# Kernel optimization log

Hardware: AMD Instinct MI355X
Metric: run time of the kernel (lower is better)

## Reference

```python
"""Two layers of a hybrid causal decoder trunk with Hymba-style parallel head groups.

Each layer (x: (BATCH, SEQ, D_MODEL), conditioning c: (BATCH, D_MODEL)):
  1. macaron half-step SwiGLU FFN   x += 1/2 * gate1 * FFN1(adaLN1(RMSNorm(x)))
  2. parallel token mixing          x += gate2 * W_out [A | B | C](adaLN2(RMSNorm(x)) W_in)
       A: stick-breaking attention (4 heads x 64), no positional encoding, strictly causal
       B: LongNet dilated sliding-window attention (4 heads x 64), patterns (128,1),(512,4),(2048,16),
          QK-norm + rotary, patterns merged by their softmax denominators
       C: HGRN2 gated linear recurrence (4 heads, state 128 x 128), per-layer forget lower bound
  3. macaron half-step SwiGLU FFN   x += 1/2 * gate3 * FFN2(adaLN3(RMSNorm(x)))
adaLN: (shift, scale, gate) for the three sub-layers = SiLU(c) W_mod + b_mod.
Output: (BATCH, SEQ, D_MODEL).
"""
import jax, jax.numpy as jnp
from jax import lax

D_MODEL = 1024
BATCH = 2
SEQ = 16384
DEPTH = 2

HEAD_DIM = 64
SB_HEADS = 4
DIL_HEADS = 4
HGRN_HEADS = 4
HGRN_DK = 128
HGRN_DV = 128
SB_WIDTH = SB_HEADS * HEAD_DIM
DIL_WIDTH = DIL_HEADS * HEAD_DIM
HGRN_WIDTH = HGRN_HEADS * HGRN_DV
HGRN_KDIM = HGRN_HEADS * HGRN_DK
MIX_WIDTH = SB_WIDTH + DIL_WIDTH + HGRN_WIDTH
IN_SPLITS = (SB_WIDTH, SB_WIDTH, SB_WIDTH, DIL_WIDTH, DIL_WIDTH, DIL_WIDTH, HGRN_KDIM, HGRN_KDIM, HGRN_WIDTH, HGRN_WIDTH)
IN_WIDTH = 3 * SB_WIDTH + 3 * DIL_WIDTH + 2 * HGRN_KDIM + 2 * HGRN_WIDTH
D_FF = 2816
QBLK = 128
HGRN_CHUNK = 64
DIL_PATTERNS = ((128, 1), (512, 4), (2048, 16))
ROPE_THETA = 10000.0
EPS = 1e-6
LB_FLOOR = 1e-30
NEG_BIG = -1e30
N_MOD = 9
HALF_STEP = 0.5


def _rmsnorm(x):
    xf = x.astype(jnp.float32)
    return (xf * lax.rsqrt(jnp.mean(xf * xf, axis=-1, keepdims=True) + EPS)).astype(x.dtype)


def _split_heads(x, n_heads):
    b, s, w = x.shape
    return x.reshape(b, s, n_heads, w // n_heads).transpose(0, 2, 1, 3)


def _merge_heads(x):
    b, h, s, d = x.shape
    return x.transpose(0, 2, 1, 3).reshape(b, s, h * d)


def _rope(x):
    s, d = x.shape[2], x.shape[3]
    half = d // 2
    inv_freq = ROPE_THETA ** (-jnp.arange(half, dtype=jnp.float32) * 2.0 / d)
    ang = jnp.arange(s, dtype=jnp.float32)[:, None] * inv_freq[None, :]
    cos, sin = jnp.cos(ang), jnp.sin(ang)
    xf = x.astype(jnp.float32)
    x1, x2 = xf[..., :half], xf[..., half:]
    return jnp.concatenate([x1 * cos - x2 * sin, x2 * cos + x1 * sin], axis=-1).astype(x.dtype)


def _swiglu(h, w_gate, w_up, w_down):
    return (jax.nn.silu(h @ w_gate) * (h @ w_up)) @ w_down


def _stick_breaking(q, k, v):
    b, h, s, d = q.shape
    nb = s // QBLK
    qf = q.astype(jnp.float32) * (d ** -0.5)
    kf = k.astype(jnp.float32)
    vf = v.astype(jnp.float32)
    q_blocks = qf.reshape(b, h, nb, QBLK, d).transpose(2, 0, 1, 3, 4)
    starts = jnp.arange(nb, dtype=jnp.int32) * QBLK
    kpos = jnp.arange(s, dtype=jnp.int32)

    def block(args):
        qb, start = args
        z = jnp.einsum('bhqd,bhkd->bhqk', qb, kf)
        qpos = start + jnp.arange(QBLK, dtype=jnp.int32)
        causal = kpos[None, :] < qpos[:, None]
        log_not_beta = jnp.where(causal, jax.nn.log_sigmoid(-z), 0.0)
        tail = lax.cumsum(log_not_beta, axis=3, reverse=True) - log_not_beta
        log_w = jnp.where(causal, jax.nn.log_sigmoid(z) + tail, NEG_BIG)
        w = jnp.exp(log_w)
        return jnp.einsum('bhqk,bhkd->bhqd', w, vf)

    out = lax.map(block, (q_blocks, starts))
    return out.transpose(1, 2, 0, 3, 4).reshape(b, h, s, d)


def _dilated_partial(q, k, v, window, dilation):
    b, h, s, d = q.shape
    steps = window // dilation
    sub_len = -(-s // (QBLK * dilation)) * QBLK
    pad = sub_len * dilation - s
    nb = sub_len // QBLK

    def to_residue(x):
        x = jnp.pad(x.astype(jnp.float32), ((0, 0), (0, 0), (0, pad), (0, 0)))
        x = x.reshape(b, h, sub_len, dilation, d).transpose(0, 1, 3, 2, 4)
        return x.reshape(b, h, dilation, nb, QBLK, d)

    qr, kr, vr = to_residue(q), to_residue(k), to_residue(v)

    def with_prev_block(x):
        prev = jnp.pad(x, ((0, 0), (0, 0), (0, 0), (1, 0), (0, 0), (0, 0)))[:, :, :, :-1]
        return jnp.concatenate([prev, x], axis=4)

    kw, vw = with_prev_block(kr), with_prev_block(vr)
    scores = jnp.einsum('bhrnqd,bhrnkd->bhrnqk', qr, kw)
    a_idx = jnp.arange(QBLK)[:, None]
    k_idx = jnp.arange(2 * QBLK)[None, :]
    dist = a_idx + QBLK - k_idx
    band = (dist >= 0) & (dist <= steps)
    valid = band[None] & ((jnp.arange(nb)[:, None, None] > 0) | (k_idx[None] >= QBLK))
    scores = jnp.where(valid, scores, NEG_BIG)
    mx = jnp.max(scores, axis=-1)
    p = jnp.where(valid, jnp.exp(scores - mx[..., None]), 0.0)
    den = jnp.sum(p, axis=-1)
    num = jnp.einsum('bhrnqk,bhrnkd->bhrnqd', p, vw)

    def back(x):
        x = x.reshape((b, h, dilation, sub_len) + x.shape[5:])
        perm = (0, 1, 3, 2) + tuple(range(4, x.ndim))
        x = x.transpose(perm).reshape((b, h, sub_len * dilation) + x.shape[4:])
        return x[:, :, :s]

    return back(num), back(den), back(mx)


def _dilated_mixture(q, k, v):
    parts = [_dilated_partial(q, k, v, w, r) for (w, r) in DIL_PATTERNS]
    m_all = parts[0][2]
    for _, _, m in parts[1:]:
        m_all = jnp.maximum(m_all, m)
    num = 0.0
    den = 0.0
    for n_i, d_i, m_i in parts:
        scale = jnp.exp(m_i - m_all)
        num = num + n_i * scale[..., None]
        den = den + d_i * scale
    return num / den[..., None]


def _hgrn2_chunkwise(q, k, v, log_f):
    b, h, s, dk = q.shape
    dv = v.shape[-1]
    n = s // HGRN_CHUNK

    def chunks(x):
        return x.astype(jnp.float32).reshape(b, h, n, HGRN_CHUNK, x.shape[-1]).transpose(2, 0, 1, 3, 4)

    qc, kc, vc = chunks(q), chunks(k), chunks(v)
    g_cum = jnp.cumsum(chunks(log_f), axis=3)
    causal = jnp.tril(jnp.ones((HGRN_CHUNK, HGRN_CHUNK), dtype=bool))[:, :, None]

    def step(state, xs):
        qb, kb, vb, gb = xs
        diff = gb[:, :, :, None, :] - gb[:, :, None, :, :]
        decay = jnp.where(causal, jnp.exp(jnp.where(causal, diff, 0.0)), 0.0)
        scores = jnp.einsum('bhtd,bhsd,bhtsd->bhts', qb, kb, decay)
        o = jnp.einsum('bhts,bhsv->bhtv', scores, vb) + jnp.einsum('bhtd,bhdv->bhtv', qb * jnp.exp(gb), state)
        g_last = gb[:, :, -1, :]
        new_state = jnp.exp(g_last)[..., None] * state + jnp.einsum('bhsd,bhsv->bhdv', kb * jnp.exp(g_last[:, :, None, :] - gb), vb)
        return new_state, o

    state0 = jnp.zeros((b, h, dk, dv), jnp.float32)
    _, o = lax.scan(step, state0, (qc, kc, vc, g_cum))
    return o.transpose(1, 2, 0, 3, 4).reshape(b, h, s, dv)


def _hybrid_mixer(h, w_in, w_out, q_norm_g, k_norm_g, hgrn_norm_g, lower_bound):
    dt = h.dtype
    proj = h @ w_in
    offsets = []
    acc = 0
    for wdt in IN_SPLITS[:-1]:
        acc += wdt
        offsets.append(acc)
    qa, ka, va, qd, kd, vd, qh, fh, ih, gh = jnp.split(proj, offsets, axis=-1)

    o_a = _stick_breaking(_split_heads(qa, SB_HEADS), _split_heads(ka, SB_HEADS), _split_heads(va, SB_HEADS))

    qd = _rope(_rmsnorm(_split_heads(qd, DIL_HEADS)) * q_norm_g) * (HEAD_DIM ** -0.5)
    kd = _rope(_rmsnorm(_split_heads(kd, DIL_HEADS)) * k_norm_g)
    o_d = _dilated_mixture(qd, kd, _split_heads(vd, DIL_HEADS))

    lb = lower_bound.reshape(HGRN_HEADS, 1, HGRN_DK).astype(jnp.float32)
    z = _split_heads(fh, HGRN_HEADS).astype(jnp.float32)
    log_f = jnp.logaddexp(jnp.log(jnp.maximum(lb, LB_FLOOR)), jnp.log1p(-lb) + jax.nn.log_sigmoid(z))
    k_h = -jnp.expm1(log_f)
    q_h = jax.nn.silu(_split_heads(qh, HGRN_HEADS))
    o_h = _hgrn2_chunkwise(q_h, k_h, _split_heads(ih, HGRN_HEADS), log_f)
    o_h = _rmsnorm(o_h) * hgrn_norm_g * jax.nn.silu(_split_heads(gh, HGRN_HEADS).astype(jnp.float32))

    y = jnp.concatenate([_merge_heads(o_a).astype(dt), _merge_heads(o_d).astype(dt), _merge_heads(o_h).astype(dt)], axis=-1)
    return y @ w_out


def setup_inputs(seed: int = 0) -> dict:
    key = jax.random.key(seed)
    ks = jax.random.split(key, 16)

    def nrm(k, shape, scale):
        return jax.random.normal(k, shape, jnp.float32) * scale

    return {
        "x": nrm(ks[0], (BATCH, SEQ, D_MODEL), 1.0),
        "c": nrm(ks[1], (BATCH, D_MODEL), 1.0),
        "w_mod": nrm(ks[2], (DEPTH, D_MODEL, N_MOD * D_MODEL), D_MODEL ** -0.5),
        "b_mod": nrm(ks[3], (DEPTH, N_MOD * D_MODEL), 0.02),
        "ffn1_w_gate": nrm(ks[4], (DEPTH, D_MODEL, D_FF), D_MODEL ** -0.5),
        "ffn1_w_up": nrm(ks[5], (DEPTH, D_MODEL, D_FF), D_MODEL ** -0.5),
        "ffn1_w_down": nrm(ks[6], (DEPTH, D_FF, D_MODEL), D_FF ** -0.5),
        "w_in": nrm(ks[7], (DEPTH, D_MODEL, IN_WIDTH), D_MODEL ** -0.5),
        "w_out": nrm(ks[8], (DEPTH, MIX_WIDTH, D_MODEL), MIX_WIDTH ** -0.5),
        "q_norm_g": 1.0 + nrm(ks[9], (DEPTH, HEAD_DIM), 0.02),
        "k_norm_g": 1.0 + nrm(ks[10], (DEPTH, HEAD_DIM), 0.02),
        "hgrn_norm_g": 1.0 + nrm(ks[11], (DEPTH, HGRN_DV), 0.02),
        "hgrn_lb_logits": nrm(ks[12], (DEPTH, HGRN_KDIM), 0.5),
        "ffn2_w_gate": nrm(ks[13], (DEPTH, D_MODEL, D_FF), D_MODEL ** -0.5),
        "ffn2_w_up": nrm(ks[14], (DEPTH, D_MODEL, D_FF), D_MODEL ** -0.5),
        "ffn2_w_down": nrm(ks[15], (DEPTH, D_FF, D_MODEL), D_FF ** -0.5),
    }


def reference(x, c, w_mod, b_mod, ffn1_w_gate, ffn1_w_up, ffn1_w_down, w_in, w_out, q_norm_g, k_norm_g, hgrn_norm_g, hgrn_lb_logits, ffn2_w_gate, ffn2_w_up, ffn2_w_down):
    lb_sm = jax.nn.softmax(hgrn_lb_logits.astype(jnp.float32), axis=0)
    lower_bounds = jnp.clip(jnp.cumsum(lb_sm, axis=0) - lb_sm[0:1], 0.0, 1.0 - EPS)
    for l in range(DEPTH):
        mod = jax.nn.silu(c) @ w_mod[l] + b_mod[l]
        sh1, sc1, g1, sh2, sc2, g2, sh3, sc3, g3 = jnp.split(mod[:, None, :], N_MOD, axis=-1)
        h = _rmsnorm(x) * (1.0 + sc1) + sh1
        x = x + HALF_STEP * g1 * _swiglu(h, ffn1_w_gate[l], ffn1_w_up[l], ffn1_w_down[l])
        h = _rmsnorm(x) * (1.0 + sc2) + sh2
        x = x + g2 * _hybrid_mixer(h, w_in[l], w_out[l], q_norm_g[l], k_norm_g[l], hgrn_norm_g[l], lower_bounds[l])
        h = _rmsnorm(x) * (1.0 + sc3) + sh3
        x = x + HALF_STEP * g3 * _swiglu(h, ffn2_w_gate[l], ffn2_w_up[l], ffn2_w_down[l])
    return x
```

## Files before the change

### kernel.hip

```cpp
#include <hip/hip_runtime.h>
#include <hip/hip_cooperative_groups.h>
#include <cstdio>
#include <cstdint>
namespace cg = cooperative_groups;

typedef unsigned short bf16_t;
typedef short bf16x8 __attribute__((ext_vector_type(8)));
typedef _Float16 f16x8 __attribute__((ext_vector_type(8)));
typedef float f32x2 __attribute__((ext_vector_type(2)));
typedef float f32x4 __attribute__((ext_vector_type(4)));
typedef float f32x16 __attribute__((ext_vector_type(16)));
typedef unsigned u32x2 __attribute__((ext_vector_type(2)));
typedef unsigned u32x4 __attribute__((ext_vector_type(4)));
typedef __bf16 bf16x2_t __attribute__((ext_vector_type(2)));

#define DI __device__ __forceinline__
#define LAS __attribute__((address_space(3)))

constexpr int D_MODEL = 1024, BATCH = 2, SEQ = 16384, DEPTH = 2, D_FF = 2816;
constexpr int M_TOK = BATCH * SEQ;
constexpr int PW = 3584;
constexpr int C_QA = 0, C_KA = 256, C_VA = 512, C_QD = 768, C_KD = 1024, C_VD = 1280, C_QH = 1536, C_FH = 2048, C_IH = 2560, C_GH = 3072;
constexpr int NMOD = 9 * D_MODEL;
constexpr float EPS = 1e-6f;
constexpr float LOG2E = 1.4426950408889634f;
constexpr int NCHUNK = SEQ / 64;

constexpr size_t MiB = 1u << 20;
constexpr size_t W_GU = (size_t)2 * D_FF * D_MODEL * 2;
constexpr size_t W_DN = (size_t)D_MODEL * D_FF * 2;
constexpr size_t W_IN = (size_t)PW * D_MODEL * 2;
constexpr size_t W_OUT = (size_t)D_MODEL * D_MODEL * 2;
constexpr size_t WL_GU1 = 0, WL_DN1 = WL_GU1 + W_GU, WL_IN = WL_DN1 + W_DN, WL_OUT = WL_IN + W_IN, WL_GU2 = WL_OUT + W_OUT, WL_DN2 = WL_GU2 + W_GU, WL_SIZE = WL_DN2 + W_DN;
static_assert(WL_SIZE == 44040192, "weights per layer");
constexpr size_t WS_WEIGHTS = 0;
constexpr size_t WS_SMALL = 84 * MiB;
constexpr size_t WS_MOD = WS_SMALL, WS_LB = WS_SMALL + 256 * 1024, WS_BAR = WS_SMALL + 512 * 1024;
constexpr size_t WS_DEC = 85 * MiB;
constexpr size_t WS_HB = 86 * MiB;
constexpr size_t WS_PNUM = WS_HB;
constexpr size_t WS_PDEN = WS_HB + 48 * MiB;
constexpr size_t WS_ACT = 150 * MiB;
constexpr size_t WS_Y = 374 * MiB;
constexpr size_t WS_ST = 438 * MiB;
constexpr size_t WS_END = 502 * MiB;

DI unsigned pk2(float lo, float hi) { f32x2 v = {lo, hi}; bf16x2_t b = __builtin_convertvector(v, bf16x2_t); return __builtin_bit_cast(unsigned, b); }
DI float bf2f(bf16_t b) { return __uint_as_float((unsigned)b << 16); }
DI float bflo(unsigned u) { return __uint_as_float(u << 16); }
DI float bfhi(unsigned u) { return __uint_as_float(u & 0xffff0000u); }
DI int crow(int reg, int h) { return (reg & 3) + 8 * (reg >> 2) + 4 * h; }
DI int krow(int s, int h, int j) { return 16 * s + 8 * (j >> 2) + 4 * h + (j & 3); }
DI float fexp2(float x) { return __builtin_amdgcn_exp2f(x); }
DI float flog2(float x) { return __builtin_amdgcn_logf(x); }
DI float frcp(float x) { return __builtin_amdgcn_rcpf(x); }
DI float silu_f(float g) { return g * frcp(1.0f + fexp2(-g * LOG2E)); }
#define MFMA_BF16(a, b, c) __builtin_amdgcn_mfma_f32_32x32x16_bf16((a), (b), (c), 0, 0, 0)
#define MFMA_F16(a, b, c) __builtin_amdgcn_mfma_f32_32x32x16_f16((a), (b), (c), 0, 0, 0)
#define LDS_WAIT() asm volatile("s_waitcnt lgkmcnt(0)" ::: "memory")

#ifdef SKIP_GEMM
#define GEMMCALL pg8::gemm_dummy
#else
#define GEMMCALL pg8::gemm_phase
#endif
namespace pg8 {
#define PG8_LAS __attribute__((address_space(3)))
constexpr int BM = 256, BK = 64, HALF = 128, HTB = HALF * BK * 2  , STAGE_BYTES = 8 * HTB, NXCD = 8, WGM = 8;

__host__ __device__ __forceinline__ int lds_byte(int r, int c) { const int st = (r >> 4) * 2 + (c >> 5), rr = r & 15, cc = c & 31, ob = rr * 64 + cc * 2; return st * 1024 + (ob ^ (((ob >> 9) & 1) << 5)); }
__host__ __device__ __forceinline__ void stage_rc(int b, int& R, int& C) { const int st = b / 1024, sb = b % 1024, swz = sb ^ (((sb >> 9) & 1) << 5); R = (st >> 1) * 16 + swz / 64; C = (st & 1) * 32 + (swz % 64) / 2; }
__host__ __device__ __forceinline__ int perm32(int rho) { const int n = rho >> 4, i = rho & 15; return 8 * (i >> 2) + 4 * n + (i & 3); }

struct Unit { int pm, pn; };
struct Gemm { const bf16_t* A; const bf16_t* Bt; int M, N, K; };

struct StaticOrder {
    int nM, nN, nwg, G, c;
    __host__ __device__ void init(int M, int N, int G_, int c_) { nM = M / BM; nN = N / BM; nwg = nM * nN; G = G_; c = c_; }
    __host__ __device__ bool next(int i, Unit& u) const {
        const long L = (long)i * G + c; if (L >= nwg) return false;
        int wgid = (int)L; { const int q = nwg / NXCD, r = nwg % NXCD, xcd = wgid % NXCD, off = wgid / NXCD; wgid = (xcd < r ? xcd * (q + 1) : r * (q + 1) + (xcd - r) * q) + off; }
        const int nig = WGM * nN, gid = wgid / nig, fm = gid * WGM, gsz = (nM - fm) < WGM ? (nM - fm) : WGM;
        u.pm = fm + ((wgid % nig) % gsz); u.pn = (wgid % nig) / gsz; return true;
    }
    __device__ __forceinline__ void a_ready(const Unit&) const {}
    __device__ __forceinline__ void done(const Unit&) const {}
};

struct EpiBf16 {
    static constexpr bool PERM = true, AFTER_DRAIN = false;
    bf16_t* O; int ldc;
    __device__ __forceinline__ void operator()(const f32x4 (&acc)[2][2][4][2], const Unit& u, int wr, int wc, int fr, int fq) const {
        const int row0 = u.pm * BM + wr * 64 + fr; const int col0 = u.pn * BM + wc * 32 + 8 * fq;
#pragma unroll
        for (int ai = 0; ai < 2; ++ai)
#pragma unroll
            for (int m = 0; m < 4; ++m) { bf16_t* rowp = O + (size_t)(row0 + ai * HALF + m * 16) * ldc + col0;
#pragma unroll
                for (int bj = 0; bj < 2; ++bj) { const f32x4 v0 = acc[ai][bj][m][0], v1 = acc[ai][bj][m][1];
                    u32x4 w; w.x = pk2(v0[0], v0[1]); w.y = pk2(v0[2], v0[3]); w.z = pk2(v1[0], v1[1]); w.w = pk2(v1[2], v1[3]);
                    *(u32x4*)(rowp + bj * HALF) = w; } }
    }
};
struct EpiSwiGLU {
    static constexpr bool PERM = true, AFTER_DRAIN = false;
    bf16_t* O; int ldc;
    __device__ __forceinline__ void operator()(const f32x4 (&acc)[2][2][4][2], const Unit& u, int wr, int wc, int fr, int fq) const {
        const int row0 = u.pm * BM + wr * 64 + fr; const int col0 = u.pn * HALF + wc * 32 + 8 * fq;
#pragma unroll
        for (int ai = 0; ai < 2; ++ai)
#pragma unroll
            for (int m = 0; m < 4; ++m) { bf16_t* rowp = O + (size_t)(row0 + ai * HALF + m * 16) * ldc + col0;
                const f32x4 g0 = acc[ai][0][m][0], g1 = acc[ai][0][m][1], u0 = acc[ai][1][m][0], u1 = acc[ai][1][m][1];
                float r[8];
#pragma unroll
                for (int e = 0; e < 4; ++e) { r[e] = silu_f(g0[e]) * u0[e]; r[4 + e] = silu_f(g1[e]) * u1[e]; }
                u32x4 w; w.x = pk2(r[0], r[1]); w.y = pk2(r[2], r[3]); w.z = pk2(r[4], r[5]); w.w = pk2(r[6], r[7]);
                *(u32x4*)rowp = w; }
    }
};
struct EpiRes {
    static constexpr bool PERM = true, AFTER_DRAIN = false;
    const float* X; float* Out; const float* gate; int gstride; float coef;
    __device__ __forceinline__ void operator()(const f32x4 (&acc)[2][2][4][2], const Unit& u, int wr, int wc, int fr, int fq) const {
        const int row0 = u.pm * BM + wr * 64 + fr; const int col0 = u.pn * BM + wc * 32 + 8 * fq;
        const float* gp = gate + (size_t)((u.pm * BM) / SEQ) * gstride + col0;
        f32x4 gv[2][2];
#pragma unroll
        for (int bj = 0; bj < 2; ++bj)
#pragma unroll
            for (int n = 0; n < 2; ++n) gv[bj][n] = *(const f32x4*)(gp + bj * HALF + 4 * n) * coef;
#pragma unroll
        for (int ai = 0; ai < 2; ++ai)
#pragma unroll
            for (int m = 0; m < 4; ++m) { const size_t ro = (size_t)(row0 + ai * HALF + m * 16) * D_MODEL + col0;
#pragma unroll
                for (int bj = 0; bj < 2; ++bj)
#pragma unroll
                    for (int n = 0; n < 2; ++n) { const f32x4 xv = *(const f32x4*)(X + ro + bj * HALF + 4 * n);
                        *(f32x4*)(Out + ro + bj * HALF + 4 * n) = xv + gv[bj][n] * acc[ai][bj][m][n]; } }
    }
};

template <class Epi, class Sched, bool ALIGN_EPI = false, bool SP2 = false>
__device__ __forceinline__ void gemm_phase(PG8_LAS unsigned char* lds, const Gemm g, const Sched& S, const Epi& E) {
    int tid_ = threadIdx.x; asm volatile("" : "+v"(tid_));
    const int tid = tid_, wid = __builtin_amdgcn_readfirstlane(tid >> 6), lane = tid & 63, wr = wid >> 2, wc = wid & 3, fr = lane & 15, fq = lane >> 4;
    const int K = g.K, nt = K / BK;
    unsigned voffA[2], voffB[2];
#pragma unroll
    for (int i = 0; i < 2; ++i) { int R, C; stage_rc(tid * 16 + i * 8192, R, C); const int Rb = Epi::PERM ? ((R & ~31) + perm32(R & 31)) : R;
        voffA[i] = (unsigned)(R * K + C) * 2u; voffB[i] = (unsigned)(Rb * K + C) * 2u; }
    const size_t kstep = (size_t)(BK * 2);
    const size_t hstep = (size_t)HALF * K * 2;
    const size_t tstep = 2 * hstep;
    const unsigned ldsw = (unsigned)wid * 1024u;
    const int aoff = lds_byte(wr * 64 + fr, fq * 8), boff = lds_byte(wc * 32 + fr, fq * 8);
#define PG8_SA(b, h) (((b) * 2 + (h)) * HTB)
#define PG8_SB(b, h) ((4 + (b) * 2 + (h)) * HTB)
#define PG8_STAGE(bufoff, gbase, voff) do { _Pragma("unroll") for (int _i = 0; _i < 2; ++_i) \
        __builtin_amdgcn_global_load_lds((const unsigned*)((const char*)(gbase) + (voff)[_i]), (PG8_LAS unsigned*)(lds + (bufoff) + ldsw + _i * 8192), 16, 0, 0); } while (0)
#define PG8_LDA(dst, b, h) do { _Pragma("unroll") for (int m = 0; m < 4; ++m) _Pragma("unroll") for (int k = 0; k < 2; ++k) dst[m][k] = *(const PG8_LAS bf16x8*)(lds + PG8_SA(b, h) + aoff + m * 2048 + k * 1024); } while (0)
#define PG8_LDB(dst, b, h) do { _Pragma("unroll") for (int n = 0; n < 2; ++n) _Pragma("unroll") for (int k = 0; k < 2; ++k) dst[n][k] = *(const PG8_LAS bf16x8*)(lds + PG8_SB(b, h) + boff + n * 2048 + k * 1024); } while (0)
// ... 81 lines not shown
        cur = nxt; cA = nA; cB = nB; ++ui;
        if constexpr (ALIGN_EPI) { if (wr == 1) PG8_BAR; }
    }
    PG8_WAIT_V(0);
    if constexpr (!ALIGN_EPI) { if (wr == 0) PG8_BAR; }
    PG8_BAR;
#undef PG8_SA
#undef PG8_SB
#undef PG8_STAGE
#undef PG8_LDA
#undef PG8_LDB
#undef PG8_MMA
#undef PG8_WAIT_V
#undef PG8_WAIT_L
#undef PG8_BAR
#undef PG8_SCHED
}
template <class Epi, class Sched, bool A=false, bool B=false> __device__ __forceinline__ void gemm_dummy(PG8_LAS unsigned char* lds, const Gemm g, const Sched& S, const Epi& E) {}
}

constexpr bool G_ALIGN = true, G_SP2 = true;
constexpr int LDS_BYTES = 147456, LDS_MISC = 131072 + 64;

struct Params {
    const float* x; const float* c; const float* w_mod; const float* b_mod;
    const float* f1g; const float* f1u; const float* f1d; const float* w_in; const float* w_out;
    const float* qng; const float* kng; const float* hng; const float* lbl;
    const float* f2g; const float* f2u; const float* f2d;
    float* out; unsigned char* ws;
};

template <class T> DI T* lau(T* p) { asm volatile("" : "+s"(p)); return p; }
DI float shx(float v, int o, int lane) { return __int_as_float(__builtin_amdgcn_ds_bpermute((lane ^ o) << 2, __float_as_int(v))); }
DI float wave_sum(float v, int lane) {
#pragma unroll
    for (int o = 1; o < 64; o <<= 1) v += shx(v, o, lane);
    return v;
}


#define XB_TMO      128
#define XB_XCNT(j)  (256  + 64 * (j))
#define XB_XSUB(j)  (1280 + 64 * (j))
#define XB_XGEN(j)  (2304 + 64 * (j))
#define XB_TOP      3328
#define XB_TOPGEN   3392
#define XCD_BAR_WORDS 3456
#define XB_SPIN_CAP (1u << 21)
DI unsigned xb_ld(unsigned* p)              { return __hip_atomic_load(p, __ATOMIC_RELAXED, __HIP_MEMORY_SCOPE_AGENT); }
DI unsigned xb_add(unsigned* p, unsigned v) { return __hip_atomic_fetch_add(p, v, __ATOMIC_RELAXED, __HIP_MEMORY_SCOPE_AGENT); }
DI unsigned xb_xcc_id() { return (unsigned)__builtin_amdgcn_s_getreg((3 << 11) | 20) & 0xFu; }
#define XB_SPIN(cond, bar) do { unsigned _sp = 0; while (cond) { __builtin_amdgcn_s_sleep(1); \
    if ((++_sp & 255u) == 0u) { if (xb_ld(&(bar)[XB_TMO])) break; if (_sp > XB_SPIN_CAP) { atomicAdd(&(bar)[XB_TMO], 1u); break; } } } } while (0)
// ... 34 lines not shown
        } else {
            XB_SPIN(xb_ld(&bar[XB_XGEN(b.x)]) == gen, bar);
            __builtin_amdgcn_fence(__ATOMIC_ACQUIRE, "agent");
            asm volatile("s_waitcnt vmcnt(0)" ::: "memory");
        }
    }
    __syncthreads();
}

DI void transpose_item(const float* W, int K, int N, bf16_t* WT, int mode, float* scr, int item, int lane) {
    const int nblk = N / 32, kb = item / nblk, nb = item % nblk, k0 = 64 * kb, n0 = 32 * nb;
    const int drow0 = (mode == 0) ? n0 : ((n0 >> 7) * 256 + (n0 & 127) + (mode == 2 ? 128 : 0));
#pragma unroll 8
    for (int i = 0; i < 32; ++i) { const int kk = 2 * i + (lane >> 5); scr[kk * 33 + (lane & 31)] = W[(size_t)(k0 + kk) * N + n0 + (lane & 31)]; }
    LDS_WAIT(); asm volatile("" ::: "memory");
    const int cch = lane & 7;
#pragma unroll
    for (int j = 0; j < 4; ++j) { const int n = (lane >> 3) + 8 * j; const float* s = scr + (8 * cch) * 33 + n;
        u32x4 o; o.x = pk2(s[0 * 33], s[1 * 33]); o.y = pk2(s[2 * 33], s[3 * 33]); o.z = pk2(s[4 * 33], s[5 * 33]); o.w = pk2(s[6 * 33], s[7 * 33]);
        *(u32x4*)(WT + (size_t)(drow0 + n) * K + k0 + 8 * cch) = o; }
    LDS_WAIT(); asm volatile("" ::: "memory");
}

DI void phase_prep(const Params& p, unsigned char* lds, int gw, int NGW, int wave, int lane) {
    float* scr = (float*)(lds + wave * 16384);
    constexpr int I_G = (D_MODEL / 64) * (D_FF / 32);
    constexpr int I_D = (D_FF / 64) * (D_MODEL / 32);
    constexpr int I_IN = (D_MODEL / 64) * (PW / 32);
    constexpr int I_OUT = (D_MODEL / 64) * (D_MODEL / 32);
    constexpr int I_LAYER = 4 * I_G + 2 * I_D + I_IN + I_OUT;
    constexpr int I_MOD = DEPTH * (NMOD / 64);
    constexpr int NITEMS = I_MOD + 1 + DEPTH * I_LAYER;
    for (int it = gw; it < NITEMS; it += NGW) {
        if (it < I_MOD) {
            const int l = it / (NMOD / 64), n = (it % (NMOD / 64)) * 64 + lane;
            for (int k = lane; k < 2 * D_MODEL; k += 64) scr[k] = silu_f(p.c[k]);
            LDS_WAIT(); asm volatile("" ::: "memory");
            const float* W = p.w_mod + (size_t)l * D_MODEL * NMOD + n;
            float a0 = 0.f, a1 = 0.f;
#pragma unroll 8
            for (int k = 0; k < D_MODEL; ++k) { const float w = W[(size_t)k * NMOD]; a0 += scr[k] * w; a1 += scr[D_MODEL + k] * w; }
            const float bm = p.b_mod[l * NMOD + n];
            float* mod = (float*)(p.ws + WS_MOD);
            mod[(l * 2 + 0) * NMOD + n] = a0 + bm; mod[(l * 2 + 1) * NMOD + n] = a1 + bm;
            LDS_WAIT(); asm volatile("" ::: "memory");
            continue;
        }
        if (it == I_MOD) {
            float* lb = (float*)(p.ws + WS_LB);
            for (int i = lane; i < 512; i += 64) { const float l0 = p.lbl[i], l1 = p.lbl[512 + i]; const float mx = fmaxf(l0, l1);
                const float e0 = __expf(l0 - mx), e1 = __expf(l1 - mx); const float s0 = e0 / (e0 + e1), s1 = e1 / (e0 + e1);
                lb[i] = fminf(fmaxf(s0 - s0, 0.f), 1.0f - EPS); lb[512 + i] = fminf(fmaxf((s0 + s1) - s0, 0.f), 1.0f - EPS); }
            continue;
        }
        int r = it - I_MOD - 1; const int l = r / I_LAYER; r -= l * I_LAYER;
        bf16_t* wl = (bf16_t*)(p.ws + WS_WEIGHTS + (size_t)l * WL_SIZE);
        const size_t o_gu = (size_t)l * D_MODEL * D_FF, o_in = (size_t)l * D_MODEL * PW, o_out = (size_t)l * D_MODEL * D_MODEL;
        if (r < I_G) { transpose_item(p.f1g + o_gu, D_MODEL, D_FF, wl + WL_GU1 / 2, 1, scr, r, lane); continue; } r -= I_G;
        if (r < I_G) { transpose_item(p.f1u + o_gu, D_MODEL, D_FF, wl + WL_GU1 / 2, 2, scr, r, lane); continue; } r -= I_G;
        if (r < I_D) { transpose_item(p.f1d + o_gu, D_FF, D_MODEL, wl + WL_DN1 / 2, 0, scr, r, lane); continue; } r -= I_D;
        if (r < I_IN) { transpose_item(p.w_in + o_in, D_MODEL, PW, wl + WL_IN / 2, 0, scr, r, lane); continue; } r -= I_IN;
        if (r < I_OUT) { transpose_item(p.w_out + o_out, D_MODEL, D_MODEL, wl + WL_OUT / 2, 0, scr, r, lane); continue; } r -= I_OUT;
        if (r < I_G) { transpose_item(p.f2g + o_gu, D_MODEL, D_FF, wl + WL_GU2 / 2, 1, scr, r, lane); continue; } r -= I_G;
        if (r < I_G) { transpose_item(p.f2u + o_gu, D_MODEL, D_FF, wl + WL_GU2 / 2, 2, scr, r, lane); continue; } r -= I_G;
        transpose_item(p.f2d + o_gu, D_FF, D_MODEL, wl + WL_DN2 / 2, 0, scr, r, lane);
    }
}

DI void phase_norm(const float* X, const float* sh, const float* sc, bf16_t* HB, int gw, int NGW, int lane) {
    for (int m = gw; m < M_TOK; m += NGW) {
        const int b = m / SEQ;
        const f32x4* xr = (const f32x4*)(X + (size_t)m * D_MODEL) + lane;
        f32x4 v[4]; float s = 0.f;
#pragma unroll
        for (int j = 0; j < 4; ++j) { v[j] = xr[64 * j]; s += (v[j].x * v[j].x + v[j].y * v[j].y) + (v[j].z * v[j].z + v[j].w * v[j].w); }
        const float r = 1.0f / sqrtf(wave_sum(s, lane) * (1.0f / D_MODEL) + EPS);
        u32x2* o8 = (u32x2*)(HB + (size_t)m * D_MODEL) + lane;
#pragma unroll
        for (int j = 0; j < 4; ++j) {
            const f32x4 scv = *((const f32x4*)(sc + (size_t)b * NMOD) + lane + 64 * j), shv = *((const f32x4*)(sh + (size_t)b * NMOD) + lane + 64 * j);
            const f32x4 h = v[j] * r * (scv + 1.0f) + shv;
            u32x2 w; w.x = pk2(h.x, h.y); w.y = pk2(h.z, h.w); o8[64 * j] = w; }
    }
}

DI void sb_unit(const bf16_t* proj, bf16_t* Y, int b, int hd, int qt, int lane) {
    const int q = lane & 31, hh = lane >> 5;
    const size_t rowbase = (size_t)b * SEQ;
    const bf16_t* qp = proj + (rowbase + qt * 32 + q) * PW + C_QA + hd * 64 + 8 * hh;
    bf16x8 qf[4];
#pragma unroll
// ... 329 lines not shown
    ss += shx(ss, 32, lane);
    float* RED = (float*)(lds + H_RED);
    if (hh == 0) RED[vt * 64 + 32 * ti + l31] = ss;
    __syncthreads();
    const int t = 32 * ti + l31;
    const float tot = RED[t] + RED[64 + t] + RED[128 + t] + RED[192 + t];
    const float rs = 1.0f / sqrtf(tot * (1.0f / 128.0f) + EPS);
    const bf16_t* gp = proj + (R0 + t) * PW + C_GH + hd * 128 + 32 * vt + 4 * hh;
    bf16_t* yp = Y + (R0 + t) * D_MODEL + 512 + hd * 128 + 32 * vt + 4 * hh;
    const float* gn = hng + 32 * vt + 4 * hh;
#pragma unroll
    for (int g = 0; g < 4; ++g) {
        const u32x2 gv = *(const u32x2*)(gp + 8 * g);
        const f32x4 nn = *(const f32x4*)(gn + 8 * g);
        const float r0 = acc[4 * g] * rs * nn.x * silu_f(bflo(gv.x)), r1 = acc[4 * g + 1] * rs * nn.y * silu_f(bfhi(gv.x));
        const float r2 = acc[4 * g + 2] * rs * nn.z * silu_f(bflo(gv.y)), r3 = acc[4 * g + 3] * rs * nn.w * silu_f(bfhi(gv.y));
        u32x2 w; w.x = pk2(r0, r1); w.y = pk2(r2, r3);
        *(u32x2*)(yp + 8 * g) = w;
    }
    __syncthreads();
}

#define CTX() \
    const Params* kp_ = (const Params*)__builtin_amdgcn_kernarg_segment_ptr(); asm volatile("" : "+s"(kp_)); const Params& p = *kp_; \
    int tid_ = threadIdx.x; asm volatile("" : "+v"(tid_)); const int tid = tid_, lane = tid & 63, wave = __builtin_amdgcn_readfirstlane(tid >> 6); \
    const int G = gridDim.x, bid = blockIdx.x; const int gw = wave * G + bid, NGW = G * 8; unsigned char* ws = p.ws; \
    (void)lane; (void)gw; (void)NGW; (void)ws; (void)tid;
#define WLP(l) ((const bf16_t*)(ws + WS_WEIGHTS + (size_t)(l) * WL_SIZE))
#define MLP(l) ((const float*)(ws + WS_MOD) + (size_t)(l) * 2 * NMOD)

template <class Epi> DI void run_gemm(PG8_LAS unsigned char* glds, const bf16_t* A, const bf16_t* Bt, int N, int K, const Epi& E) {
    int G_ = gridDim.x, b_ = blockIdx.x; asm volatile("" : "+s"(G_), "+s"(b_));
    pg8::Gemm g{A, Bt, M_TOK, N, K}; pg8::StaticOrder S; S.init(M_TOK, N, G_, b_);
    GEMMCALL<Epi, pg8::StaticOrder, G_ALIGN, G_SP2>(glds, g, S, E);
}

__global__ void __launch_bounds__(512) fwd_kernel(Params p_unused) {
    extern __shared__ __attribute__((aligned(16))) unsigned char lds[];
    cg::grid_group grid = cg::this_grid();
    PG8_LAS unsigned char* glds = (PG8_LAS unsigned char*)lds;
    { CTX(); if (tid < 2) ((volatile LAS unsigned*)(glds + LDS_MISC))[tid] = 0u;
      if (bid == 0) { unsigned* bw = (unsigned*)(ws + WS_BAR); for (int i = tid; i < XCD_BAR_WORDS; i += 512) bw[i] = 0u; } }
#ifndef SKIP_PREP
    { CTX(); phase_prep(p, lds, gw, NGW, wave, lane); }
#endif
    grid.sync();
    { CTX(); if (tid == 0) (void)xb_add((unsigned*)(ws + WS_BAR) + XB_XCNT(xb_xcc_id()), 1u); }
#define GRID_BAR() do { CTX(); XcdBarrier xb_; xb_.bar = (unsigned*)(ws + WS_BAR); xb_.x = xb_xcc_id(); xb_.st = (volatile LAS unsigned*)(glds + LDS_MISC); xcd_barrier(xb_); } while (0)

#pragma unroll 1
    for (int l = 0; l < DEPTH; ++l) {
        { CTX(); const float* ml = MLP(l); phase_norm((l == 0) ? p.x : p.out, ml + 0 * D_MODEL, ml + 1 * D_MODEL, (bf16_t*)(ws + WS_HB), gw, NGW, lane); }
        GRID_BAR();
        { CTX(); run_gemm(glds, (const bf16_t*)(ws + WS_HB), WLP(l) + WL_GU1 / 2, 2 * D_FF, D_MODEL, pg8::EpiSwiGLU{(bf16_t*)(ws + WS_ACT), D_FF}); }
        GRID_BAR();
        { CTX(); run_gemm(glds, (const bf16_t*)(ws + WS_ACT), WLP(l) + WL_DN1 / 2, D_MODEL, D_FF, pg8::EpiRes{(l == 0) ? p.x : p.out, p.out, MLP(l) + 2 * D_MODEL, NMOD, 0.5f}); }
        GRID_BAR();
        { CTX(); const float* ml = MLP(l); phase_norm(p.out, ml + 3 * D_MODEL, ml + 4 * D_MODEL, (bf16_t*)(ws + WS_HB), gw, NGW, lane); }
        GRID_BAR();
        { CTX(); run_gemm(glds, (const bf16_t*)(ws + WS_HB), WLP(l) + WL_IN / 2, PW, D_MODEL, pg8::EpiBf16{(bf16_t*)(ws + WS_ACT), PW}); }
        GRID_BAR();
#ifndef SKIP_H1
        { CTX(); for (int u = bid; u < 8 * NCHUNK; u += G) hgrn_h1_unit(lds, (const bf16_t*)(ws + WS_ACT), (const float*)(ws + WS_LB) + l * 512, (bf16_t*)(ws + WS_ST), (float*)(ws + WS_DEC), u, tid, wave, lane); }
#endif
#ifndef SKIP_QK
        { CTX(); for (int m = gw; m < M_TOK; m += NGW) qkprep_token((bf16_t*)(ws + WS_ACT), p.qng + l * 64, p.kng + l * 64, m, lane); }
#endif
#ifndef SKIP_SB
        { CTX(); for (int u = gw; u < 8 * (SEQ / 32); u += NGW) { const int bh = u / (SEQ / 32), qt = (SEQ / 32 - 1) - u % (SEQ / 32); sb_unit((const bf16_t*)(ws + WS_ACT), (bf16_t*)(ws + WS_Y), bh >> 2, bh & 3, qt, lane); } }
#endif
        GRID_BAR();
#ifndef SKIP_SCAN
        { CTX(); hgrn_scan((bf16_t*)(ws + WS_ST), (const float*)(ws + WS_DEC), bid * 512 + tid); }
#endif
#ifndef SKIP_DIL
        { CTX();
            float gq = fabsf(p.qng[l * 64 + lane]), gk = fabsf(p.kng[l * 64 + lane]);
#pragma unroll
            for (int o = 1; o < 64; o <<= 1) { gq = fmaxf(gq, shx(gq, o, lane)); gk = fmaxf(gk, shx(gk, o, lane)); }
            const float m2 = 8.0f * gq * gk * LOG2E;
            for (int u = gw; u < 3 * 8 * 512; u += NGW) {
                const int pat = u / 4096, rem = u % 4096, bh = rem / 512, tile = rem % 512;
                const int tpr = 512 >> (2 * pat);
                dil_unit((const bf16_t*)(ws + WS_ACT), (bf16_t*)(ws + WS_PNUM), (float*)(ws + WS_PDEN), bh >> 2, bh & 3, pat, tile / tpr, tile % tpr, m2, lane);
            }
        }
#endif
        GRID_BAR();
#ifndef SKIP_H3
        { CTX(); for (int u = bid; u < 8 * NCHUNK; u += G) hgrn_h3_unit(lds, (const bf16_t*)(ws + WS_ACT), (const float*)(ws + WS_LB) + l * 512, (const bf16_t*)(ws + WS_ST), p.hng + l * 128, (bf16_t*)(ws + WS_Y), u, tid, wave, lane); }
#endif
        { CTX(); for (int m = gw; m < M_TOK; m += NGW) dil_merge_row((const bf16_t*)(ws + WS_PNUM), (const float*)(ws + WS_PDEN), (bf16_t*)(ws + WS_Y), m, lane); }
        GRID_BAR();
        { CTX(); run_gemm(glds, (const bf16_t*)(ws + WS_Y), WLP(l) + WL_OUT / 2, D_MODEL, D_MODEL, pg8::EpiRes{p.out, p.out, MLP(l) + 5 * D_MODEL, NMOD, 1.0f}); }
        GRID_BAR();
        { CTX(); const float* ml = MLP(l); phase_norm(p.out, ml + 6 * D_MODEL, ml + 7 * D_MODEL, (bf16_t*)(ws + WS_HB), gw, NGW, lane); }
        GRID_BAR();
        { CTX(); run_gemm(glds, (const bf16_t*)(ws + WS_HB), WLP(l) + WL_GU2 / 2, 2 * D_FF, D_MODEL, pg8::EpiSwiGLU{(bf16_t*)(ws + WS_ACT), D_FF}); }
        GRID_BAR();
        { CTX(); run_gemm(glds, (const bf16_t*)(ws + WS_ACT), WLP(l) + WL_DN2 / 2, D_MODEL, D_FF, pg8::EpiRes{p.out, p.out, MLP(l) + 8 * D_MODEL, NMOD, 0.5f}); }
        GRID_BAR();
    }
}

extern "C" void kernel_launch(void* const* d_in, const int* in_sizes, int n_in, void* d_out, int out_size, void* d_ws, size_t ws_size, hipStream_t stream) {
    static int grid = 0;
    if (grid == 0) {
        if (n_in != 16 || ws_size < WS_END) { fprintf(stderr, "kernel_launch: unexpected n_in %d / ws %zu\n", n_in, ws_size); grid = -1; return; }
        int dev = 0, cus = 0, per_cu = 0;
        hipGetDevice(&dev);
        hipDeviceGetAttribute(&cus, hipDeviceAttributeMultiprocessorCount, dev);
        if (hipFuncSetAttribute((const void*)fwd_kernel, hipFuncAttributeMaxDynamicSharedMemorySize, LDS_BYTES) != hipSuccess) { fprintf(stderr, "kernel_launch: hipFuncSetAttribute failed\n"); grid = -1; return; }
        if (hipOccupancyMaxActiveBlocksPerMultiprocessor(&per_cu, (const void*)fwd_kernel, 512, LDS_BYTES) != hipSuccess || per_cu < 1) { fprintf(stderr, "kernel_launch: occupancy query gave %d\n", per_cu); per_cu = 1; }
        (void)hipGetLastError();
        grid = cus * per_cu;
    }
    if (grid < 0) return;
    Params p{};
    p.x = (const float*)d_in[0]; p.c = (const float*)d_in[1]; p.w_mod = (const float*)d_in[2]; p.b_mod = (const float*)d_in[3];
    p.f1g = (const float*)d_in[4]; p.f1u = (const float*)d_in[5]; p.f1d = (const float*)d_in[6]; p.w_in = (const float*)d_in[7]; p.w_out = (const float*)d_in[8];
    p.qng = (const float*)d_in[9]; p.kng = (const float*)d_in[10]; p.hng = (const float*)d_in[11]; p.lbl = (const float*)d_in[12];
    p.f2g = (const float*)d_in[13]; p.f2u = (const float*)d_in[14]; p.f2d = (const float*)d_in[15];
    p.out = (float*)d_out; p.ws = (unsigned char*)d_ws;
// ... 5 lines not shown
```

Measured before the change: 4.524 ms.

## Fold RMSNorm and adaLN into GEMM epilogues, removing standalone norm phases

Removes the separate row-normalization phases (and their grid barriers) by having each residual-update epilogue write the scaled bf16 input for the next GEMM and atomically accumulate per-row sums of squares. The following GEMM's epilogue then multiplies its accumulator by the row rsqrt and adds a precomputed shift·W term, computed once per layer in a new prep phase. This saves a full pass over the fp32 residual per sub-layer and three barriers per layer, at the cost of atomics, extra epilogue work, and a change in rounding because normalization is applied after the bf16 matmul.

```diff
diff --git a/kernel.hip b/kernel.hip
--- a/kernel.hip
+++ b/kernel.hip
@@ -43,7 +43,10 @@
 constexpr size_t WS_ACT = 150 * MiB;
 constexpr size_t WS_Y = 374 * MiB;
 constexpr size_t WS_ST = 438 * MiB;
-constexpr size_t WS_END = 502 * MiB;
+constexpr size_t WS_RS = 502 * MiB;
+constexpr size_t WS_SHW = 503 * MiB;
+constexpr int SHW_N = 2 * D_FF + PW + 2 * D_FF;
+constexpr size_t WS_END = 504 * MiB;
 
 DI unsigned pk2(float lo, float hi) { f32x2 v = {lo, hi}; bf16x2_t b = __builtin_convertvector(v, bf16x2_t); return __builtin_bit_cast(unsigned, b); }
 DI float bf2f(bf16_t b) { return __uint_as_float((unsigned)b << 16); }
@@ -59,6 +62,14 @@
 #define MFMA_F16(a, b, c) __builtin_amdgcn_mfma_f32_32x32x16_f16((a), (b), (c), 0, 0, 0)
 #define LDS_WAIT() asm volatile("s_waitcnt lgkmcnt(0)" ::: "memory")
 
+struct Params {
+    const float* x; const float* c; const float* w_mod; const float* b_mod;
+    const float* f1g; const float* f1u; const float* f1d; const float* w_in; const float* w_out;
+    const float* qng; const float* kng; const float* hng; const float* lbl;
+    const float* f2g; const float* f2u; const float* f2d;
+    float* out; unsigned char* ws;
+};
+
 #ifdef SKIP_GEMM
 #define GEMMCALL pg8::gemm_dummy
 #else
@@ -88,31 +99,50 @@
     __device__ __forceinline__ void done(const Unit&) const {}
 };
 
+#define EPI_PARAMS() const __attribute__((address_space(4))) Params* kq_ = (const __attribute__((address_space(4))) Params*)__builtin_amdgcn_kernarg_segment_ptr(); asm volatile("" : "+s"(kq_)); \
+    unsigned char* const ws = kq_->ws
+__device__ __forceinline__ float row_rs(const float* rowss, int row) { return 1.0f / sqrtf(rowss[row] * (1.0f / D_MODEL) + EPS); }
 struct EpiBf16 {
     static constexpr bool PERM = true, AFTER_DRAIN = false;
-    bf16_t* O; int ldc;
+    int ldc, rs_idx, shw_off  ;
     __device__ __forceinline__ void operator()(const f32x4 (&acc)[2][2][4][2], const Unit& u, int wr, int wc, int fr, int fq) const {
+        EPI_PARAMS();
+        bf16_t* O = (bf16_t*)(ws + WS_ACT); const float* rowss = (const float*)(ws + WS_RS) + (size_t)rs_idx * M_TOK; const float* shw = (const float*)(ws + WS_SHW) + shw_off;
         const int row0 = u.pm * BM + wr * 64 + fr; const int col0 = u.pn * BM + wc * 32 + 8 * fq;
+        const float* sp = shw + (size_t)((u.pm * BM) / SEQ) * SHW_N + col0;
+        f32x4 sv[2][2];
+#pragma unroll
+        for (int bj = 0; bj < 2; ++bj)
+#pragma unroll
+            for (int n = 0; n < 2; ++n) sv[bj][n] = *(const f32x4*)(sp + bj * HALF + 4 * n);
 #pragma unroll
         for (int ai = 0; ai < 2; ++ai)
 #pragma unroll
-            for (int m = 0; m < 4; ++m) { bf16_t* rowp = O + (size_t)(row0 + ai * HALF + m * 16) * ldc + col0;
-#pragma unroll
-                for (int bj = 0; bj < 2; ++bj) { const f32x4 v0 = acc[ai][bj][m][0], v1 = acc[ai][bj][m][1];
+            for (int m = 0; m < 4; ++m) { const int row = row0 + ai * HALF + m * 16; bf16_t* rowp = O + (size_t)row * ldc + col0; const float rs = row_rs(rowss, row);
+#pragma unroll
+                for (int bj = 0; bj < 2; ++bj) { const f32x4 v0 = acc[ai][bj][m][0] * rs + sv[bj][0], v1 = acc[ai][bj][m][1] * rs + sv[bj][1];
                     u32x4 w; w.x = pk2(v0[0], v0[1]); w.y = pk2(v0[2], v0[3]); w.z = pk2(v1[0], v1[1]); w.w = pk2(v1[2], v1[3]);
                     *(u32x4*)(rowp + bj * HALF) = w; } }
     }
 };
 struct EpiSwiGLU {
     static constexpr bool PERM = true, AFTER_DRAIN = false;
-    bf16_t* O; int ldc;
+    int ldc, rs_idx, shw_off;
     __device__ __forceinline__ void operator()(const f32x4 (&acc)[2][2][4][2], const Unit& u, int wr, int wc, int fr, int fq) const {
+        EPI_PARAMS();
+        bf16_t* O = (bf16_t*)(ws + WS_ACT); const float* rowss = (const float*)(ws + WS_RS) + (size_t)rs_idx * M_TOK; const float* shw = (const float*)(ws + WS_SHW) + shw_off;
         const int row0 = u.pm * BM + wr * 64 + fr; const int col0 = u.pn * HALF + wc * 32 + 8 * fq;
+        const float* sp = shw + (size_t)((u.pm * BM) / SEQ) * SHW_N + u.pn * BM + wc * 32 + 8 * fq;
+        f32x4 sv[2][2];
+#pragma unroll
+        for (int bj = 0; bj < 2; ++bj)
+#pragma unroll
+            for (int n = 0; n < 2; ++n) sv[bj][n] = *(const f32x4*)(sp + bj * HALF + 4 * n);
 #pragma unroll
         for (int ai = 0; ai < 2; ++ai)
 #pragma unroll
-            for (int m = 0; m < 4; ++m) { bf16_t* rowp = O + (size_t)(row0 + ai * HALF + m * 16) * ldc + col0;
-                const f32x4 g0 = acc[ai][0][m][0], g1 = acc[ai][0][m][1], u0 = acc[ai][1][m][0], u1 = acc[ai][1][m][1];
+            for (int m = 0; m < 4; ++m) { const int row = row0 + ai * HALF + m * 16; bf16_t* rowp = O + (size_t)row * ldc + col0; const float rs = row_rs(rowss, row);
+                const f32x4 g0 = acc[ai][0][m][0] * rs + sv[0][0], g1 = acc[ai][0][m][1] * rs + sv[0][1], u0 = acc[ai][1][m][0] * rs + sv[1][0], u1 = acc[ai][1][m][1] * rs + sv[1][1];
                 float r[8];
 #pragma unroll
                 for (int e = 0; e < 4; ++e) { r[e] = silu_f(g0[e]) * u0[e]; r[4 + e] = silu_f(g1[e]) * u1[e]; }
@@ -122,24 +152,41 @@
 };
 struct EpiRes {
     static constexpr bool PERM = true, AFTER_DRAIN = false;
-    const float* X; float* Out; const float* gate; int gstride; float coef;
+    int x_is_input, gate_off  , scn_off, rs_idx; float coef;
     __device__ __forceinline__ void operator()(const f32x4 (&acc)[2][2][4][2], const Unit& u, int wr, int wc, int fr, int fq) const {
+        EPI_PARAMS();
+        float* Out = kq_->out; const float* X = x_is_input ? kq_->x : (const float*)Out;
+        bf16_t* HB = (bf16_t*)(ws + WS_HB); float* rowss = (float*)(ws + WS_RS) + (size_t)rs_idx * M_TOK;
         const int row0 = u.pm * BM + wr * 64 + fr; const int col0 = u.pn * BM + wc * 32 + 8 * fq;
-        const float* gp = gate + (size_t)((u.pm * BM) / SEQ) * gstride + col0;
-        f32x4 gv[2][2];
+        const int b = (u.pm * BM) / SEQ;
+        const float* gp = (const float*)(ws + WS_MOD) + gate_off + (size_t)b * NMOD + col0;
+        const float* scp = (const float*)(ws + WS_MOD) + scn_off + (size_t)b * NMOD + col0;
+        f32x4 gv[2][2], sc[2][2];
 #pragma unroll
         for (int bj = 0; bj < 2; ++bj)
 #pragma unroll
-            for (int n = 0; n < 2; ++n) gv[bj][n] = *(const f32x4*)(gp + bj * HALF + 4 * n) * coef;
+            for (int n = 0; n < 2; ++n) { gv[bj][n] = *(const f32x4*)(gp + bj * HALF + 4 * n) * coef; sc[bj][n] = *(const f32x4*)(scp + bj * HALF + 4 * n) + 1.0f; }
+        const int lane = threadIdx.x & 63;
 #pragma unroll
         for (int ai = 0; ai < 2; ++ai)
 #pragma unroll
-            for (int m = 0; m < 4; ++m) { const size_t ro = (size_t)(row0 + ai * HALF + m * 16) * D_MODEL + col0;
-#pragma unroll
-                for (int bj = 0; bj < 2; ++bj)
+            for (int m = 0; m < 4; ++m) { const int row = row0 + ai * HALF + m * 16; const size_t ro = (size_t)row * D_MODEL + col0;
+                float ssq = 0.f;
+#pragma unroll
+                for (int bj = 0; bj < 2; ++bj) {
+                    f32x4 xn[2];
 #pragma unroll
                     for (int n = 0; n < 2; ++n) { const f32x4 xv = *(const f32x4*)(X + ro + bj * HALF + 4 * n);
-                        *(f32x4*)(Out + ro + bj * HALF + 4 * n) = xv + gv[bj][n] * acc[ai][bj][m][n]; } }
+                        xn[n] = xv + gv[bj][n] * acc[ai][bj][m][n]; *(f32x4*)(Out + ro + bj * HALF + 4 * n) = xn[n]; }
+                    ssq += (xn[0][0] * xn[0][0] + xn[0][1] * xn[0][1]) + (xn[0][2] * xn[0][2] + xn[0][3] * xn[0][3]) + (xn[1][0] * xn[1][0] + xn[1][1] * xn[1][1]) + (xn[1][2] * xn[1][2] + xn[1][3] * xn[1][3]);
+                    const f32x4 h0 = xn[0] * sc[bj][0], h1 = xn[1] * sc[bj][1];
+                    u32x4 w; w.x = pk2(h0[0], h0[1]); w.y = pk2(h0[2], h0[3]); w.z = pk2(h1[0], h1[1]); w.w = pk2(h1[2], h1[3]);
+                    *(u32x4*)(HB + ro + bj * HALF) = w;
+                }
+                ssq += __int_as_float(__builtin_amdgcn_ds_bpermute((lane ^ 16) << 2, __float_as_int(ssq)));
+                ssq += __int_as_float(__builtin_amdgcn_ds_bpermute((lane ^ 32) << 2, __float_as_int(ssq)));
+                if (fq == 0) atomicAdd(rowss + row, ssq);
+            }
     }
 };
 
@@ -267,13 +314,6 @@
 constexpr bool G_ALIGN = true, G_SP2 = true;
 constexpr int LDS_BYTES = 147456, LDS_MISC = 131072 + 64;
 
-struct Params {
-    const float* x; const float* c; const float* w_mod; const float* b_mod;
-    const float* f1g; const float* f1u; const float* f1d; const float* w_in; const float* w_out;
-    const float* qng; const float* kng; const float* hng; const float* lbl;
-    const float* f2g; const float* f2u; const float* f2d;
-    float* out; unsigned char* ws;
-};
 
 template <class T> DI T* lau(T* p) { asm volatile("" : "+s"(p)); return p; }
 DI float shx(float v, int o, int lane) { return __int_as_float(__builtin_amdgcn_ds_bpermute((lane ^ o) << 2, __float_as_int(v))); }
@@ -354,7 +394,7 @@
     LDS_WAIT(); asm volatile("" ::: "memory");
 }
 
-DI void phase_prep(const Params& p, unsigned char* lds, int gw, int NGW, int wave, int lane) {
+template <class PT> DI void phase_prep(const PT& p, unsigned char* lds, int gw, int NGW, int wave, int lane) {
     float* scr = (float*)(lds + wave * 16384);
     constexpr int I_G = (D_MODEL / 64) * (D_FF / 32);
     constexpr int I_D = (D_FF / 64) * (D_MODEL / 32);
@@ -399,6 +439,44 @@
     }
 }
 
+
+template <class PT> DI void phase_prep2(const PT& p, unsigned char* ws, int gw, int NGW, int lane) {
+    const float* mod = (const float*)(ws + WS_MOD);
+    float* SHW = (float*)(ws + WS_SHW);
+    for (int it = gw; it < DEPTH * SHW_N; it += NGW) {
+        const int l = it / SHW_N, j = it % SHW_N;
+        const bf16_t* wl = (const bf16_t*)(ws + WS_WEIGHTS + (size_t)l * WL_SIZE); const bf16_t* row; int shsel;
+        if (j < 2 * D_FF) { row = wl + WL_GU1 / 2 + (size_t)j * D_MODEL; shsel = 0; }
+        else if (j < 2 * D_FF + PW) { row = wl + WL_IN / 2 + (size_t)(j - 2 * D_FF) * D_MODEL; shsel = 3; }
+        else { row = wl + WL_GU2 / 2 + (size_t)(j - 2 * D_FF - PW) * D_MODEL; shsel = 6; }
+        const float* sh0 = mod + (size_t)(l * 2) * NMOD + shsel * D_MODEL; const float* sh1 = sh0 + NMOD;
+        float a0 = 0.f, a1 = 0.f;
+#pragma unroll
+        for (int h = 0; h < 2; ++h) { const int k0 = h * 512 + 8 * lane; const u32x4 w = *(const u32x4*)(row + k0);
+            const float wv[8] = {bflo(w.x), bfhi(w.x), bflo(w.y), bfhi(w.y), bflo(w.z), bfhi(w.z), bflo(w.w), bfhi(w.w)};
+            const f32x4 s00 = *(const f32x4*)(sh0 + k0), s01 = *(const f32x4*)(sh0 + k0 + 4), s10 = *(const f32x4*)(sh1 + k0), s11 = *(const f32x4*)(sh1 + k0 + 4);
+#pragma unroll
+            for (int e = 0; e < 4; ++e) { a0 += wv[e] * s00[e] + wv[4 + e] * s01[e]; a1 += wv[e] * s10[e] + wv[4 + e] * s11[e]; } }
+        a0 = wave_sum(a0, lane); a1 = wave_sum(a1, lane);
+        if (lane == 0) { SHW[(size_t)(l * 2 + 0) * SHW_N + j] = a0; SHW[(size_t)(l * 2 + 1) * SHW_N + j] = a1; }
+    }
+    bf16_t* HB = (bf16_t*)(ws + WS_HB); float* RS = (float*)(ws + WS_RS);
+    for (int m = gw; m < M_TOK; m += NGW) {
+        const int b = m / SEQ;
+        const f32x4* xr = (const f32x4*)(p.x + (size_t)m * D_MODEL) + lane;
+        const float* sc = mod + (size_t)b * NMOD + 1 * D_MODEL;
+        f32x4 v[4]; float ss = 0.f;
+#pragma unroll
+        for (int j = 0; j < 4; ++j) { v[j] = xr[64 * j]; ss += (v[j].x * v[j].x + v[j].y * v[j].y) + (v[j].z * v[j].z + v[j].w * v[j].w); }
+        ss = wave_sum(ss, lane);
+        if (lane == 0) RS[m] = ss;
+        u32x2* o8 = (u32x2*)(HB + (size_t)m * D_MODEL) + lane;
+#pragma unroll
+        for (int j = 0; j < 4; ++j) { const f32x4 h = v[j] * (*((const f32x4*)sc + lane + 64 * j) + 1.0f);
+            u32x2 w; w.x = pk2(h.x, h.y); w.y = pk2(h.z, h.w); o8[64 * j] = w; }
+    }
+}
+
 DI void phase_norm(const float* X, const float* sh, const float* sc, bf16_t* HB, int gw, int NGW, int lane) {
     for (int m = gw; m < M_TOK; m += NGW) {
         const int b = m / SEQ;
@@ -774,14 +852,14 @@
 }
 
 #define CTX() \
-    const Params* kp_ = (const Params*)__builtin_amdgcn_kernarg_segment_ptr(); asm volatile("" : "+s"(kp_)); const Params& p = *kp_; \
+    const __attribute__((address_space(4))) Params* kp_ = (const __attribute__((address_space(4))) Params*)__builtin_amdgcn_kernarg_segment_ptr(); asm volatile("" : "+s"(kp_)); const __attribute__((address_space(4))) Params& p = *kp_; \
     int tid_ = threadIdx.x; asm volatile("" : "+v"(tid_)); const int tid = tid_, lane = tid & 63, wave = __builtin_amdgcn_readfirstlane(tid >> 6); \
     const int G = gridDim.x, bid = blockIdx.x; const int gw = wave * G + bid, NGW = G * 8; unsigned char* ws = p.ws; \
     (void)lane; (void)gw; (void)NGW; (void)ws; (void)tid;
 #define WLP(l) ((const bf16_t*)(ws + WS_WEIGHTS + (size_t)(l) * WL_SIZE))
 #define MLP(l) ((const float*)(ws + WS_MOD) + (size_t)(l) * 2 * NMOD)
 
-template <class Epi> DI void run_gemm(PG8_LAS unsigned char* glds, const bf16_t* A, const bf16_t* Bt, int N, int K, const Epi& E) {
+template <class Epi> DI void run_gemm(PG8_LAS unsigned char* glds, const bf16_t* A, const bf16_t* Bt, int N, int K, const Epi E) {
     int G_ = gridDim.x, b_ = blockIdx.x; asm volatile("" : "+s"(G_), "+s"(b_));
     pg8::Gemm g{A, Bt, M_TOK, N, K}; pg8::StaticOrder S; S.init(M_TOK, N, G_, b_);
     GEMMCALL<Epi, pg8::StaticOrder, G_ALIGN, G_SP2>(glds, g, S, E);
@@ -792,25 +870,26 @@
     cg::grid_group grid = cg::this_grid();
     PG8_LAS unsigned char* glds = (PG8_LAS unsigned char*)lds;
     { CTX(); if (tid < 2) ((volatile LAS unsigned*)(glds + LDS_MISC))[tid] = 0u;
-      if (bid == 0) { unsigned* bw = (unsigned*)(ws + WS_BAR); for (int i = tid; i < XCD_BAR_WORDS; i += 512) bw[i] = 0u; } }
+      if (bid == 0) { unsigned* bw = (unsigned*)(ws + WS_BAR); for (int i = tid; i < XCD_BAR_WORDS; i += 512) bw[i] = 0u; }
+      { float* RS = (float*)(ws + WS_RS); for (int i = bid * 512 + tid; i < (DEPTH + 1) * 3 * M_TOK; i += G * 512) RS[i] = 0.f; } }
 #ifndef SKIP_PREP
     { CTX(); phase_prep(p, lds, gw, NGW, wave, lane); }
 #endif
     grid.sync();
     { CTX(); if (tid == 0) (void)xb_add((unsigned*)(ws + WS_BAR) + XB_XCNT(xb_xcc_id()), 1u); }
 #define GRID_BAR() do { CTX(); XcdBarrier xb_; xb_.bar = (unsigned*)(ws + WS_BAR); xb_.x = xb_xcc_id(); xb_.st = (volatile LAS unsigned*)(glds + LDS_MISC); xcd_barrier(xb_); } while (0)
+    { CTX(); phase_prep2(p, ws, gw, NGW, lane); }
+    GRID_BAR();
+#define RSP(l, k) ((float*)(ws + WS_RS) + (size_t)((l) * 3 + (k)) * M_TOK)
+#define SHWP(l) ((const float*)(ws + WS_SHW) + (size_t)(l) * 2 * SHW_N)
 
 #pragma unroll 1
     for (int l = 0; l < DEPTH; ++l) {
-        { CTX(); const float* ml = MLP(l); phase_norm((l == 0) ? p.x : p.out, ml + 0 * D_MODEL, ml + 1 * D_MODEL, (bf16_t*)(ws + WS_HB), gw, NGW, lane); }
+        { CTX(); run_gemm(glds, (const bf16_t*)(ws + WS_HB), WLP(l) + WL_GU1 / 2, 2 * D_FF, D_MODEL, pg8::EpiSwiGLU{D_FF, l * 3 + 0, l * 2 * SHW_N}); }
         GRID_BAR();
-        { CTX(); run_gemm(glds, (const bf16_t*)(ws + WS_HB), WLP(l) + WL_GU1 / 2, 2 * D_FF, D_MODEL, pg8::EpiSwiGLU{(bf16_t*)(ws + WS_ACT), D_FF}); }
+        { CTX(); run_gemm(glds, (const bf16_t*)(ws + WS_ACT), WLP(l) + WL_DN1 / 2, D_MODEL, D_FF, pg8::EpiRes{(l == 0) ? 1 : 0, l * 2 * NMOD + 2 * D_MODEL, l * 2 * NMOD + 4 * D_MODEL, l * 3 + 1, 0.5f}); }
         GRID_BAR();
-        { CTX(); run_gemm(glds, (const bf16_t*)(ws + WS_ACT), WLP(l) + WL_DN1 / 2, D_MODEL, D_FF, pg8::EpiRes{(l == 0) ? p.x : p.out, p.out, MLP(l) + 2 * D_MODEL, NMOD, 0.5f}); }
-        GRID_BAR();
-        { CTX(); const float* ml = MLP(l); phase_norm(p.out, ml + 3 * D_MODEL, ml + 4 * D_MODEL, (bf16_t*)(ws + WS_HB), gw, NGW, lane); }
-        GRID_BAR();
-        { CTX(); run_gemm(glds, (const bf16_t*)(ws + WS_HB), WLP(l) + WL_IN / 2, PW, D_MODEL, pg8::EpiBf16{(bf16_t*)(ws + WS_ACT), PW}); }
+        { CTX(); run_gemm(glds, (const bf16_t*)(ws + WS_HB), WLP(l) + WL_IN / 2, PW, D_MODEL, pg8::EpiBf16{PW, l * 3 + 1, l * 2 * SHW_N + 2 * D_FF}); }
         GRID_BAR();
 #ifndef SKIP_H1
         { CTX(); for (int u = bid; u < 8 * NCHUNK; u += G) hgrn_h1_unit(lds, (const bf16_t*)(ws + WS_ACT), (const float*)(ws + WS_LB) + l * 512, (bf16_t*)(ws + WS_ST), (float*)(ws + WS_DEC), u, tid, wave, lane); }
@@ -844,13 +923,11 @@
 #endif
         { CTX(); for (int m = gw; m < M_TOK; m += NGW) dil_merge_row((const bf16_t*)(ws + WS_PNUM), (const float*)(ws + WS_PDEN), (bf16_t*)(ws + WS_Y), m, lane); }
         GRID_BAR();
-        { CTX(); run_gemm(glds, (const bf16_t*)(ws + WS_Y), WLP(l) + WL_OUT / 2, D_MODEL, D_MODEL, pg8::EpiRes{p.out, p.out, MLP(l) + 5 * D_MODEL, NMOD, 1.0f}); }
+        { CTX(); run_gemm(glds, (const bf16_t*)(ws + WS_Y), WLP(l) + WL_OUT / 2, D_MODEL, D_MODEL, pg8::EpiRes{0, l * 2 * NMOD + 5 * D_MODEL, l * 2 * NMOD + 7 * D_MODEL, l * 3 + 2, 1.0f}); }
         GRID_BAR();
-        { CTX(); const float* ml = MLP(l); phase_norm(p.out, ml + 6 * D_MODEL, ml + 7 * D_MODEL, (bf16_t*)(ws + WS_HB), gw, NGW, lane); }
+        { CTX(); run_gemm(glds, (const bf16_t*)(ws + WS_HB), WLP(l) + WL_GU2 / 2, 2 * D_FF, D_MODEL, pg8::EpiSwiGLU{D_FF, l * 3 + 2, l * 2 * SHW_N + 2 * D_FF + PW}); }
         GRID_BAR();
-        { CTX(); run_gemm(glds, (const bf16_t*)(ws + WS_HB), WLP(l) + WL_GU2 / 2, 2 * D_FF, D_MODEL, pg8::EpiSwiGLU{(bf16_t*)(ws + WS_ACT), D_FF}); }
-        GRID_BAR();
-        { CTX(); run_gemm(glds, (const bf16_t*)(ws + WS_ACT), WLP(l) + WL_DN2 / 2, D_MODEL, D_FF, pg8::EpiRes{p.out, p.out, MLP(l) + 8 * D_MODEL, NMOD, 0.5f}); }
+        { CTX(); run_gemm(glds, (const bf16_t*)(ws + WS_ACT), WLP(l) + WL_DN2 / 2, D_MODEL, D_FF, pg8::EpiRes{0, l * 2 * NMOD + 8 * D_MODEL, ((l + 1 < DEPTH) ? l + 1 : l) * 2 * NMOD + 1 * D_MODEL, (l + 1) * 3 + 0, 0.5f}); }
         GRID_BAR();
     }
 }
```

Result: faster. 4.177 ms (-7.7%).
